# Kernel optimization log

Hardware: AMD Instinct MI355X
Metric: run time of the kernel (lower is better)

The kernel has to match this reference:

```python
"""Hybrid bidirectional encoder block (Hymba-style parallel head groups).

Each layer: sandwich RMSNorm around (a) a token-mixing sub-layer whose single
combined input projection is partitioned between a bidirectional RWKV-7 time
mixer (16 heads x 64) and a Conformer convolution module (1024 channels),
whose outputs are concatenated into one output projection, and (b) a dense
squared-ReLU MLP (4*D_MODEL).

Inputs : x_prompt (BATCH, SEQ, D_MODEL), x_sample (DEC_BATCH, DEC_SEQ, D_MODEL),
         per-layer weights stacked on a leading DEPTH axis.
Outputs: (y_prompt (BATCH, SEQ, D_MODEL), y_sample (DEC_BATCH, DEC_SEQ, D_MODEL)).
"""
import jax, jax.numpy as jnp
from jax import lax

D_MODEL = 2048
BATCH = 2
SEQ = 8192
DEPTH = 1
DEC_BATCH = 1
DEC_SEQ = 8192

D_RWKV = D_MODEL // 2
D_CONV = D_MODEL - D_RWKV
HEAD_DIM = 64
N_HEADS = D_RWKV // HEAD_DIM
DECAY_LORA = 64
AAA_LORA = 64
GATE_LORA = 160
CONV_WIDTH = 31
CONV_HALF = CONV_WIDTH // 2
D_FF = 4 * D_MODEL
RMS_EPS = 1e-6
LN_EPS = 1e-5
GN_EPS = 64e-5
L2_EPS = 1e-12
RWKV_COLS = 3 * D_RWKV + 2 * DECAY_LORA + 2 * AAA_LORA + GATE_LORA
IN_COLS = RWKV_COLS + 2 * D_CONV


def _rms(x, g):
    xf = x.astype(jnp.float32)
    y = xf * lax.rsqrt(jnp.mean(xf * xf, axis=-1, keepdims=True) + RMS_EPS)
    return (y * g.astype(jnp.float32)).astype(x.dtype)


def _centred_shift(z, mu_prev, mu_next):
    zp = jnp.pad(z, ((0, 0), (1, 0), (0, 0)))[:, :-1]
    zn = jnp.pad(z, ((0, 0), (0, 1), (0, 0)))[:, 1:]
    return z + mu_prev * (zp - z) + mu_next * (zn - z)


def _wkv_scan(r, w, k, v, kk, a, reverse):
    B, T, H, N = r.shape

    def step(S, inp):
        r_t, w_t, k_t, v_t, kk_t, a_t = inp
        sa = jnp.einsum('bhvk,bhk->bhv', S, kk_t)
        S = (S * w_t[:, :, None, :]
             - jnp.einsum('bhv,bhk->bhvk', sa, kk_t * a_t)
             + jnp.einsum('bhv,bhk->bhvk', v_t, k_t))
        y = jnp.einsum('bhvk,bhk->bhv', S, r_t)
        return S, y

    xs = tuple(jnp.swapaxes(t, 0, 1) for t in (r, w, k, v, kk, a))
    S0 = jnp.zeros((B, H, N, N), jnp.float32)
    _, y = lax.scan(step, S0, xs, reverse=reverse)
    return jnp.swapaxes(y, 0, 1)


def _heads(t):
    B, T, _ = t.shape
    return t.reshape(B, T, N_HEADS, HEAD_DIM)


def _rwkv_direction(r, k, v, kk, xw, xa, w0, w2, a0, a2, k_a, reverse):
    w_log = -jax.nn.softplus(-(w0 + jnp.tanh(xw) @ w2)) - 0.5
    w = jnp.exp(-jnp.exp(w_log))
    a = jax.nn.sigmoid(a0 + xa @ a2)
    k_mod = k * (1.0 + (a - 1.0) * k_a)
    return _wkv_scan(_heads(r), _heads(w), _heads(k_mod), _heads(v), kk, _heads(a), reverse)


def _layer(x, g_pre_mix, w_in, mu_prev, mu_next, w0_f, w2_f, w0_b, w2_b,
           a0_f, a2_f, a0_b, a2_b, g2, k_k, k_a, r_k, gn_w, gn_b,
           dw_w, dw_b, cln_w, cln_b, w_out, g_post_mix, g_pre_mlp,
           w_up, w_down, g_post_mlp):
    B, T, _ = x.shape
    h = _rms(x, g_pre_mix)
    z = h @ w_in
    z_rwkv = _centred_shift(z[..., :RWKV_COLS], mu_prev, mu_next).astype(jnp.float32)
    z_conv = z[..., RWKV_COLS:]

    o = 0
    r = z_rwkv[..., o:o + D_RWKV]; o += D_RWKV
    k = z_rwkv[..., o:o + D_RWKV]; o += D_RWKV
    v = z_rwkv[..., o:o + D_RWKV]; o += D_RWKV
    xw_f = z_rwkv[..., o:o + DECAY_LORA]; o += DECAY_LORA
    xw_b = z_rwkv[..., o:o + DECAY_LORA]; o += DECAY_LORA
    xa_f = z_rwkv[..., o:o + AAA_LORA]; o += AAA_LORA
    xa_b = z_rwkv[..., o:o + AAA_LORA]; o += AAA_LORA
    xg = z_rwkv[..., o:o + GATE_LORA]

    f32 = lambda t: t.astype(jnp.float32)
    g = jax.nn.sigmoid(xg) @ f32(g2)
    kk = _heads(k * f32(k_k))
    kk = kk / jnp.maximum(jnp.sqrt(jnp.sum(kk * kk, axis=-1, keepdims=True)), L2_EPS)

    y_f = _rwkv_direction(r, k, v, kk, xw_f, xa_f, f32(w0_f), f32(w2_f), f32(a0_f), f32(a2_f), f32(k_a), False)
    y_b = _rwkv_direction(r, k, v, kk, xw_b, xa_b, f32(w0_b), f32(w2_b), f32(a0_b), f32(a2_b), f32(k_a), True)
    y = y_f + y_b

    mu = jnp.mean(y, axis=-1, keepdims=True)
    var = jnp.mean(jnp.square(y - mu), axis=-1, keepdims=True)
    y = ((y - mu) * lax.rsqrt(var + GN_EPS)).reshape(B, T, D_RWKV) * f32(gn_w) + f32(gn_b)
    rh, kh, vh = _heads(r), _heads(k), _heads(v)
    bonus = (jnp.sum(rh * kh * f32(r_k), axis=-1, keepdims=True) * vh).reshape(B, T, D_RWKV)
    o_rwkv = ((y + bonus) * g).astype(x.dtype)

    u = z_conv[..., :D_CONV] * jax.nn.sigmoid(z_conv[..., D_CONV:])
    c = lax.conv_general_dilated(u, dw_w[:, None, :], window_strides=(1,),
                                 padding=((CONV_HALF, CONV_HALF),),
                                 dimension_numbers=('NWC', 'WIO', 'NWC'),
                                 feature_group_count=D_CONV) + dw_b
    cf = c.astype(jnp.float32)
    cm = jnp.mean(cf, axis=-1, keepdims=True)
    cv = jnp.mean(jnp.square(cf - cm), axis=-1, keepdims=True)
    cf = (cf - cm) * lax.rsqrt(cv + LN_EPS) * f32(cln_w) + f32(cln_b)
    o_conv = jax.nn.silu(cf).astype(x.dtype)

    mix = jnp.concatenate([o_rwkv, o_conv], axis=-1) @ w_out
    x = x + _rms(mix, g_post_mix)

    hm = _rms(x, g_pre_mlp)
    ff = jnp.square(jax.nn.relu(hm @ w_up)) @ w_down
    return x + _rms(ff, g_post_mlp)


def _trunk(x, weights):
    for l in range(DEPTH):
        x = _layer(x, *[p[l] for p in weights])
    return x


def setup_inputs(seed: int = 0) -> dict:
    key = jax.random.key(seed)
    ks = jax.random.split(key, 32)
    nrm = lambda k, shape, s: jax.random.normal(k, shape, jnp.float32) * s
    L = DEPTH
    return {
        "x_prompt": nrm(ks[0], (BATCH, SEQ, D_MODEL), 1.0),
        "x_sample": nrm(ks[1], (DEC_BATCH, DEC_SEQ, D_MODEL), 1.0),
        "g_pre_mix": 1.0 + nrm(ks[2], (L, D_MODEL), 0.02),
        "w_in": nrm(ks[3], (L, D_MODEL, IN_COLS), D_MODEL ** -0.5),
        "mu_prev": jax.random.uniform(ks[4], (L, RWKV_COLS), jnp.float32, 0.0, 0.5),
        "mu_next": jax.random.uniform(ks[5], (L, RWKV_COLS), jnp.float32, 0.0, 0.5),
        "w0_f": jax.random.uniform(ks[6], (L, D_RWKV), jnp.float32, -1.5, 0.5),
        "w2_f": nrm(ks[7], (L, DECAY_LORA, D_RWKV), 0.1 * DECAY_LORA ** -0.5),
        "w0_b": jax.random.uniform(ks[8], (L, D_RWKV), jnp.float32, -1.5, 0.5),
        "w2_b": nrm(ks[9], (L, DECAY_LORA, D_RWKV), 0.1 * DECAY_LORA ** -0.5),
        "a0_f": nrm(ks[10], (L, D_RWKV), 0.1),
        "a2_f": nrm(ks[11], (L, AAA_LORA, D_RWKV), 0.1 * AAA_LORA ** -0.5),
        "a0_b": nrm(ks[12], (L, D_RWKV), 0.1),
        "a2_b": nrm(ks[13], (L, AAA_LORA, D_RWKV), 0.1 * AAA_LORA ** -0.5),
        "g2": nrm(ks[14], (L, GATE_LORA, D_RWKV), GATE_LORA ** -0.5),
        "k_k": 0.85 + nrm(ks[15], (L, D_RWKV), 0.02),
        "k_a": 1.0 + nrm(ks[16], (L, D_RWKV), 0.02),
        "r_k": nrm(ks[17], (L, N_HEADS, HEAD_DIM), 0.1),
        "gn_w": 1.0 + nrm(ks[18], (L, D_RWKV), 0.02),
        "gn_b": nrm(ks[19], (L, D_RWKV), 0.01),
        "dw_w": nrm(ks[20], (L, CONV_WIDTH, D_CONV), CONV_WIDTH ** -0.5),
        "dw_b": nrm(ks[21], (L, D_CONV), 0.01),
        "cln_w": 1.0 + nrm(ks[22], (L, D_CONV), 0.02),
        "cln_b": nrm(ks[23], (L, D_CONV), 0.01),
        "w_out": nrm(ks[24], (L, D_MODEL, D_MODEL), D_MODEL ** -0.5),
        "g_post_mix": 1.0 + nrm(ks[25], (L, D_MODEL), 0.02),
        "g_pre_mlp": 1.0 + nrm(ks[26], (L, D_MODEL), 0.02),
        "w_up": nrm(ks[27], (L, D_MODEL, D_FF), D_MODEL ** -0.5),
        "w_down": nrm(ks[28], (L, D_FF, D_MODEL), D_FF ** -0.5),
        "g_post_mlp": 1.0 + nrm(ks[29], (L, D_MODEL), 0.02),
    }


def reference(x_prompt, x_sample, g_pre_mix, w_in, mu_prev, mu_next, w0_f, w2_f,
              w0_b, w2_b, a0_f, a2_f, a0_b, a2_b, g2, k_k, k_a, r_k, gn_w, gn_b,
              dw_w, dw_b, cln_w, cln_b, w_out, g_post_mix, g_pre_mlp, w_up,
              w_down, g_post_mlp):
    weights = (g_pre_mix, w_in, mu_prev, mu_next, w0_f, w2_f, w0_b, w2_b,
               a0_f, a2_f, a0_b, a2_b, g2, k_k, k_a, r_k, gn_w, gn_b,
               dw_w, dw_b, cln_w, cln_b, w_out, g_post_mix, g_pre_mlp,
               w_up, w_down, g_post_mlp)
    y_prompt = _trunk(x_prompt, weights)
    y_sample = _trunk(x_sample, weights)
    return (y_prompt, y_sample)
```

## Files before the change

### kernel.hip

```cpp
#include <hip/hip_runtime.h>
#include <hip/hip_cooperative_groups.h>
#include <cstdio>
#include <cstdint>
namespace cg = cooperative_groups;
namespace pg8 {
#define PG8_LAS __attribute__((address_space(3)))
typedef unsigned short bf16_t;
typedef short bf16x8 __attribute__((ext_vector_type(8)));
typedef float f32x4 __attribute__((ext_vector_type(4)));
typedef unsigned u32x4 __attribute__((ext_vector_type(4)));
constexpr int BM = 256, BK = 64, HALF = 128, HTB = HALF * BK * 2  , STAGE_BYTES = 8 * HTB, NXCD = 8, WGM = 8;

__host__ __device__ __forceinline__ int lds_byte(int r, int c) { const int st = (r >> 4) * 2 + (c >> 5), rr = r & 15, cc = c & 31, ob = rr * 64 + cc * 2; return st * 1024 + (ob ^ (((ob >> 9) & 1) << 5)); }
__host__ __device__ __forceinline__ void stage_rc(int b, int& R, int& C) { const int st = b / 1024, sb = b % 1024, swz = sb ^ (((sb >> 9) & 1) << 5); R = (st >> 1) * 16 + swz / 64; C = (st & 1) * 32 + (swz % 64) / 2; }
__host__ __device__ __forceinline__ int perm32(int rho) { const int n = rho >> 4, i = rho & 15; return 8 * (i >> 2) + 4 * n + (i & 3); }

struct Unit { int pm, pn; };
struct Gemm { const bf16_t* A; const bf16_t* Bt; int M, N, K; };

struct StaticOrder {
    int nM, nN, nwg, G, c;
    __host__ __device__ void init(int M, int N, int G_, int c_) { nM = M / BM; nN = N / BM; nwg = nM * nN; G = G_; c = c_; }
    __host__ __device__ bool next(int i, Unit& u) const {
        const long L = (long)i * G + c; if (L >= nwg) return false;
// ... 211 lines not shown
    const int c = lane & 7;
#pragma unroll
    for (int j = 0; j < 4; ++j) { const int n = (lane >> 3) + 8 * j; const LAS float* s = scr + (8 * c) * 33 + n;
        v4u o; o.x = pk2(s[0 * 33], s[1 * 33]); o.y = pk2(s[2 * 33], s[3 * 33]); o.z = pk2(s[4 * 33], s[5 * 33]); o.w = pk2(s[6 * 33], s[7 * 33]);
        *(v4u*)(WT + (size_t)(dr0 + n) * ldt + k0 + 8 * c) = o; }
    LDS_WAIT(); asm volatile("" ::: "memory");
}
__device__ __forceinline__ void rms_row_bf16(const float* xr_, const float* g, bf16* orow, int lane) {
    const f32x4* xr = (const f32x4*)xr_ + lane; const f32x4* gr = (const f32x4*)g + lane;
    f32x4 v[8]; float s = 0.f;
#pragma unroll
    for (int j = 0; j < 8; ++j) { v[j] = xr[64 * j]; s += (v[j].x * v[j].x + v[j].y * v[j].y) + (v[j].z * v[j].z + v[j].w * v[j].w); }
    const float rstd = 1.f / sqrtf(wave_sum(s) * (1.f / DM) + 1e-6f);
    v2u* o8 = (v2u*)orow + lane;
#pragma unroll
    for (int j = 0; j < 8; ++j) { const f32x4 gg = gr[64 * j]; v2u o; o.x = pk2(v[j].x * rstd * gg.x, v[j].y * rstd * gg.y); o.y = pk2(v[j].z * rstd * gg.z, v[j].w * rstd * gg.w); o8[64 * j] = o; }
}
__device__ __forceinline__ void p0_prologue(const Args& a, LAS unsigned char* lds, int gw, int NGW, int wave, int lane) {
    unsigned char* ws = a.ws;
    LAS float* scr = (LAS float*)(lds + wave * 16384);
    bf16* WIN = (bf16*)(ws + WS_WIN); bf16* WOUT = (bf16*)(ws + WS_WOUT);
    constexpr int I_IN = 32 * 173, I_OUT = 32 * 64, I_S = 32;
    constexpr int NITEMS = I_IN + I_OUT + 4 * I_S;
    for (int it = gw; it < NITEMS; it += NGW) {
        int r = it;
        if (r < I_IN) { const int kb = r / 173, nb = r % 173, sc0 = nb * 32; const int dr0 = sc0 < 3072 ? sc0 : (sc0 < 3488 ? ZC_L + (sc0 - 3072) : ZC_CA + (sc0 - 3488));
            tr_item(a.in[3], 5536, kb * 64, sc0, WIN, DM, dr0, scr, lane); continue; } r -= I_IN;
        if (r < I_OUT) { tr_item(a.in[24], DM, (r / 64) * 64, (r % 64) * 32, WOUT, DM, (r % 64) * 32, scr, lane); continue; } r -= I_OUT;
        { const int which = r / I_S, nb = r % I_S; const float* src = which == 0 ? a.in[7] : which == 1 ? a.in[9] : which == 2 ? a.in[11] : a.in[13];
          bf16* dst = (bf16*)(ws + WS_SMALL + (which == 0 ? SM_W2TF : which == 1 ? SM_W2TB : which == 2 ? SM_A2TF : SM_A2TB));
          tr_item(src, DR, 0, nb * 32, dst, 64, nb * 32, scr, lane); }
    }
    { const int gt = gw * 64 + lane, NGT = NGW * 64;
      v4u zz = {0u, 0u, 0u, 0u}; v4u* zp = (v4u*)(WIN + (size_t)5536 * DM);
      for (int i = gt; i < 96 * DM / 8; i += NGT) zp[i] = zz;
      bf16* G2T = (bf16*)(ws + WS_SMALL + SM_G2T); const float* g2 = a.in[14];
      for (int i = gt; i < 160 * 1024; i += NGT) { const int k = i >> 10, n = i & 1023; G2T[n * 160 + k] = (bf16)f2bf(g2[i]); } }
    bf16* H = (bf16*)(ws + WS_H);
    for (int m = gw; m < NTOK; m += NGW) rms_row_bf16(xrow(a, m), a.in[2], H + (size_t)m * DM, lane);
}
__device__ __forceinline__ void p0_mlp_weights(const Args& a, LAS unsigned char* lds, int gw, int NGW, int wave, int lane) {
    unsigned char* ws = a.ws;
    LAS float* scr = (LAS float*)(lds + wave * 16384);
    bf16* WUP = (bf16*)(ws + WS_WUP); bf16* WDN = (bf16*)(ws + WS_WDN);
    constexpr int I_UP = 32 * 256, I_DN = 128 * 64;
    for (int it = gw; it < I_UP + I_DN; it += NGW) {
        int r = it;
        if (r < I_UP) { tr_item(a.in[27], DFF, (r / 256) * 64, (r % 256) * 32, WUP, DM, (r % 256) * 32, scr, lane); continue; } r -= I_UP;
        tr_item(a.in[28], DM, (r / 64) * 64, (r % 64) * 32, WDN, DFF, (r % 64) * 32, scr, lane);
    }
}

__device__ __forceinline__ void shift_phase(const Args& a, int gw, int NGW, int lane) {
    unsigned char* ws = a.ws;
    const bf16* Z = (const bf16*)(ws + WS_ZM);
    bf16* RS = (bf16*)((unsigned char*)a.out + OUT_RS); bf16* KS = (bf16*)((unsigned char*)a.out + OUT_KS);
    bf16* VS = (bf16*)((unsigned char*)a.out + OUT_VS); bf16* KK = (bf16*)((unsigned char*)a.out + OUT_KK);
    bf16* XL = (bf16*)(ws + WS_XL); bf16* XG = (bf16*)(ws + WS_XG); float* BONUS = (float*)(ws + WS_BONUS);
    const float* mup = a.in[4]; const float* mun = a.in[5]; const float* k_k = a.in[15]; const float* r_k = a.in[17];
    const int hp2 = lane >> 5, n2 = (lane & 31) * 2;
    for (int m = gw; m < NTOK; m += NGW) {
        const int t = m & (SEQ - 1); const bool hp = t > 0, hn = t < SEQ - 1;
        const bf16* z0 = Z + (size_t)m * ZMLD; const bf16* zp = z0 - ZMLD; const bf16* zn = z0 + ZMLD;
#pragma unroll 2
        for (int hh = 0; hh < 8; ++hh) {
            const int c = (hh * 2 + hp2) * 64 + n2;
            float s[3][2];
#pragma unroll
            for (int ar = 0; ar < 3; ++ar) { const int col = ar * 1024 + c;
                const unsigned zc = *(const unsigned*)(z0 + col); const unsigned zpv = hp ? *(const unsigned*)(zp + col) : 0u; const unsigned znv = hn ? *(const unsigned*)(zn + col) : 0u;
                const f32x2 mp = *(const f32x2*)(mup + col), mn = *(const f32x2*)(mun + col);
                const float x0 = lo2f(zc), x1 = hi2f(zc);
                s[ar][0] = x0 + mp.x * (lo2f(zpv) - x0) + mn.x * (lo2f(znv) - x0);
                s[ar][1] = x1 + mp.y * (hi2f(zpv) - x1) + mn.y * (hi2f(znv) - x1); }
            const f32x2 kkw = *(const f32x2*)(k_k + c), rkw = *(const f32x2*)(r_k + c);
            const float kr0 = s[1][0] * kkw.x, kr1 = s[1][1] * kkw.y;
            float ss = kr0 * kr0 + kr1 * kr1, bs = s[0][0] * s[1][0] * rkw.x + s[0][1] * s[1][1] * rkw.y;
#pragma unroll
            for (int o = 1; o < 32; o <<= 1) { ss += __shfl_xor(ss, o); bs += __shfl_xor(bs, o); }
            const float inv = 1.f / fmaxf(sqrtf(ss), 1e-12f);
            const size_t o = (size_t)m * DR + c;
            *(unsigned*)(RS + o) = pk2(s[0][0], s[0][1]); *(unsigned*)(KS + o) = pk2(s[1][0], s[1][1]);
            *(unsigned*)(VS + o) = pk2(s[2][0], s[2][1]); *(unsigned*)(KK + o) = pk2(kr0 * inv, kr1 * inv);
            if ((lane & 31) == 0) BONUS[m * 16 + hh * 2 + hp2] = bs;
        }
#pragma unroll
        for (int p = 0; p < 7; ++p) { const int j = p * 64 + lane;
            if (j < 416) { const int col = ZM_L + j, og = 3072 + j;
                const float x0 = lo2f(z0[col]); const float xp = hp ? lo2f(zp[col]) : 0.f; const float xn = hn ? lo2f(zn[col]) : 0.f;
                const float sv = x0 + mup[og] * (xp - x0) + mun[og] * (xn - x0);
                if (j < 128) XL[(size_t)m * 256 + j] = (bf16)f2bf(ftanh(sv));
                else if (j < 256) XL[(size_t)m * 256 + j] = (bf16)f2bf(sv);
                else XG[(size_t)m * 160 + (j - 256)] = (bf16)f2bf(fsigmoid(sv)); } }
    }
}

#define TR_STAGE(D_, N_) { const bool up_ = (lane & (D_)) != 0; _Pragma("unroll") for (int i_ = 0; i_ < (N_) / 2; ++i_) { \
    const float keep_ = up_ ? vals[i_ + (N_) / 2] : vals[i_]; const float send_ = up_ ? vals[i_] : vals[i_ + (N_) / 2]; vals[i_] = keep_ + __shfl_xor(send_, (D_)); } }
__device__ __forceinline__ void conv_phase(const Args& a, unsigned char* lds, int tid, int wave, int lane, int u0, int ustride) {
    unsigned char* ws = a.ws;
    const bf16* Z = (const bf16*)(ws + WS_ZC); bf16* MIXIN = (bf16*)(ws + WS_H);
    h2* utile = (h2*)lds;
    float* part = (float*)(lds + 126976);
    f32x2* stats = (f32x2*)(lds + 126976 + 2048);
    const float* dw_w = a.in[20]; const float* dw_b = a.in[21]; const float* cln_w = a.in[22]; const float* cln_b = a.in[23];
    const int cp = tid;
    for (int unit = u0; unit < NTOK / 32; unit += ustride) {
        const int m0 = unit * 32, t0 = m0 & (SEQ - 1);
        for (int idx = tid; idx < 62 * 512; idx += 512) { const int row = idx >> 9, c2 = idx & 511; const int t = t0 - 15 + row;
            h2 u = {(_Float16)0.f, (_Float16)0.f};
            if (t >= 0 && t < SEQ) { const bf16* zr = Z + (size_t)(m0 - 15 + row) * ZCLD; const unsigned za = *(const unsigned*)(zr + 2 * c2), zb = *(const unsigned*)(zr + 1024 + 2 * c2);
                u.x = (_Float16)(lo2f(za) * fsigmoid(lo2f(zb))); u.y = (_Float16)(hi2f(za) * fsigmoid(hi2f(zb))); }
            utile[idx] = u; }
        __syncthreads();
        f32x2 w[31];
#pragma unroll
        for (int j = 0; j < 31; ++j) w[j] = *(const f32x2*)(dw_w + j * 1024 + 2 * cp);
        const f32x2 bias = *(const f32x2*)(dw_b + 2 * cp);
        f32x2 out[32];
#pragma unroll
        for (int tb = 0; tb < 4; ++tb) {
            f32x2 acc[8];
#pragma unroll
            for (int o = 0; o < 8; ++o) acc[o] = bias;
#pragma unroll
            for (int jj = 0; jj < 38; ++jj) { const h2 uh = utile[(tb * 8 + jj) * 512 + cp]; const f32x2 u = {(float)uh.x, (float)uh.y};
#pragma unroll
                for (int o = 0; o < 8; ++o) { const int j = jj - o; if (j >= 0 && j < 31) acc[o] = u * w[j] + acc[o]; } }
#pragma unroll
            for (int o = 0; o < 8; ++o) out[tb * 8 + o] = acc[o];
            asm volatile("" ::: "memory");
        }
        float vals[64];
#pragma unroll
        for (int t = 0; t < 32; ++t) { vals[2 * t] = out[t].x + out[t].y; vals[2 * t + 1] = out[t].x * out[t].x + out[t].y * out[t].y; }
        TR_STAGE(32, 64) TR_STAGE(16, 32) TR_STAGE(8, 16) TR_STAGE(4, 8) TR_STAGE(2, 4) TR_STAGE(1, 2)
        part[wave * 64 + lane] = vals[0];
        __syncthreads();
        if (tid < 32) { float s = 0.f, q = 0.f;
#pragma unroll
            for (int wv = 0; wv < 8; ++wv) { s += part[wv * 64 + 2 * tid]; q += part[wv * 64 + 2 * tid + 1]; }
            const float mean = s * (1.f / 1024.f); const float var = q * (1.f / 1024.f) - mean * mean;
            stats[tid] = (f32x2){mean, 1.f / sqrtf(var + 1e-5f)}; }
        __syncthreads();
        const f32x2 lw = *(const f32x2*)(cln_w + 2 * cp), lb = *(const f32x2*)(cln_b + 2 * cp);
#pragma unroll
        for (int t = 0; t < 32; ++t) { const f32x2 st = stats[t];
            const float y0 = (out[t].x - st.x) * st.y * lw.x + lb.x, y1 = (out[t].y - st.x) * st.y * lw.y + lb.y;
            *(unsigned*)(MIXIN + (size_t)(m0 + t) * DM + DR + 2 * cp) = pk2(y0 * fsigmoid(y0), y1 * fsigmoid(y1)); }
        __syncthreads();
    }
}

constexpr int SC_LD = 68, SC_ARR = 32 * SC_LD, SC_ARR4 = SC_ARR / 4, SC_BUF = (5 * SC_ARR + SC_LD) * 4;
struct ScanOps { f32x4 q0, q1, a0, a1, m0, m1, r0, r1; float vv; };
__device__ __forceinline__ void ld_ops(ScanOps& o, const float* cb, int i, int ks, int rr) {
    const f32x4* p = (const f32x4*)(cb + i * SC_LD + ks * 8);
    o.q0 = p[0]; o.q1 = p[1]; o.a0 = p[SC_ARR4]; o.a1 = p[SC_ARR4 + 1]; o.m0 = p[2 * SC_ARR4]; o.m1 = p[2 * SC_ARR4 + 1]; o.r0 = p[3 * SC_ARR4]; o.r1 = p[3 * SC_ARR4 + 1];
    o.vv = cb[4 * SC_ARR + i * SC_LD + rr];
}
__device__ __forceinline__ void scan_phase(const Args& a, unsigned char* lds, int wave, int lane) {
    if (blockIdx.x >= 192) {
        const int wi = blockIdx.x - 192, nw = gridDim.x - 192;
        conv_phase(a, lds, threadIdx.x, wave, lane, wi, nw);
        p0_mlp_weights(a, (LAS unsigned char*)lds, wi * NWAVES + wave, nw * NWAVES, wave, lane);
        return;
    }
    unsigned char* ws = a.ws;
    const int scan = blockIdx.x >> 1, half = blockIdx.x & 1, dir = scan & 1, sh = scan >> 1, seq = sh >> 4, h = sh & 15;
    const size_t row0 = (size_t)seq * SEQ;
    const bf16* RS = (const bf16*)((unsigned char*)a.out + OUT_RS); const bf16* KS = (const bf16*)((unsigned char*)a.out + OUT_KS);
    const bf16* VS = (const bf16*)((unsigned char*)a.out + OUT_VS); const bf16* KK = (const bf16*)((unsigned char*)a.out + OUT_KK);
    const bf16* XL = (const bf16*)(ws + WS_XL);
    float* Y = (float*)(ws + (dir ? WS_YB : WS_YF));
    constexpr int NCH = SEQ / 32;
    const int ks = lane & 7, rr = half * 32 + (wave & 3) * 8 + (lane >> 3);
    f32x2 S0 = {0.f, 0.f}, S1 = S0, S2 = S0, S3 = S0;
    float* ybase = Y + row0 * DR + h * 64 + rr;
    const int pw = wave & 3, fr = lane & 15, fq = lane >> 4, cl = pw * 16 + fq * 4, gcol = h * 64 + cl;
    bf16x8 Bw0, Bw1, Ba0, Ba1; f32x4 w0v, a0v, kav;
    {
        const bf16* W2T = (const bf16*)(ws + WS_SMALL + (dir ? SM_W2TB : SM_W2TF)); const bf16* A2T = (const bf16*)(ws + WS_SMALL + (dir ? SM_A2TB : SM_A2TF));
        const size_t bo = (size_t)(h * 64 + pw * 16 + fr) * 64 + fq * 8;
        Bw0 = *(const bf16x8*)(W2T + bo); Bw1 = *(const bf16x8*)(W2T + bo + 32); Ba0 = *(const bf16x8*)(A2T + bo); Ba1 = *(const bf16x8*)(A2T + bo + 32);
        w0v = *(const f32x4*)((dir ? a.in[8] : a.in[6]) + gcol); a0v = *(const f32x4*)((dir ? a.in[12] : a.in[10]) + gcol); kav = *(const f32x4*)(a.in[16] + gcol);
    }
    for (int c = 0; c <= NCH; ++c) {
        if (wave >= 4) {
            if (c < NCH) {
                float* cb = (float*)(lds + (c & 1) * SC_BUF);
                f32x4 off = {0.f, 0.f, 0.f, 0.f};
#pragma unroll
                for (int mt = 0; mt < 2; ++mt) {
                    const int i = mt * 16 + fr, step = c * 32 + i, t = dir ? (SEQ - 1 - step) : step; const size_t m = row0 + t;
                    const bf16* xl = XL + m * 256 + dir * 64 + fq * 8;
                    const bf16x8 At0 = *(const bf16x8*)(xl), At1 = *(const bf16x8*)(xl + 32), Aa0 = *(const bf16x8*)(xl + 128), Aa1 = *(const bf16x8*)(xl + 160);
                    const size_t go = m * DR + gcol;
                    const v2u r4 = *(const v2u*)(RS + go), k4 = *(const v2u*)(KS + go), v4 = *(const v2u*)(VS + go), q4 = *(const v2u*)(KK + go);
                    f32x4 aw = {0.f, 0.f, 0.f, 0.f}, aa = aw;
                    aw = __builtin_amdgcn_mfma_f32_16x16x32_bf16(Bw0, At0, aw, 0, 0, 0); aw = __builtin_amdgcn_mfma_f32_16x16x32_bf16(Bw1, At1, aw, 0, 0, 0);
                    aa = __builtin_amdgcn_mfma_f32_16x16x32_bf16(Ba0, Aa0, aa, 0, 0, 0); aa = __builtin_amdgcn_mfma_f32_16x16x32_bf16(Ba1, Aa1, aa, 0, 0, 0);
                    const f32x4 rv = {lo2f(r4.x), hi2f(r4.x), lo2f(r4.y), hi2f(r4.y)}, kv = {lo2f(k4.x), hi2f(k4.x), lo2f(k4.y), hi2f(k4.y)};
                    const f32x4 vv = {lo2f(v4.x), hi2f(v4.x), lo2f(v4.y), hi2f(v4.y)}, qv = {lo2f(q4.x), hi2f(q4.x), lo2f(q4.y), hi2f(q4.y)};
                    f32x4 lw, cum, av, pm1, pin, pp;
#pragma unroll
                    for (int j = 0; j < 4; ++j) {
                        lw[j] = -0.87500596f * fsigmoid(w0v[j] + aw[j]); av[j] = fsigmoid(a0v[j] + aa[j]);
                        float x = lw[j]; x += dppf<0x111>(x); x += dppf<0x112>(x); x += dppf<0x114>(x); x += dppf<0x118>(x);
                        cum[j] = x + off[j];
                        pm1[j] = __builtin_amdgcn_exp2f(cum[j] - lw[j]); pin[j] = __builtin_amdgcn_exp2f(-cum[j]); pp[j] = __builtin_amdgcn_exp2f(cum[j]);
                    }
                    if (mt == 0) {
#pragma unroll
                        for (int j = 0; j < 4; ++j) off[j] = __shfl(cum[j], (lane & 48) | 15);
                    }
                    f32x4* dst = (f32x4*)(cb + i * SC_LD + cl);
                    dst[0] = qv * pm1; dst[SC_ARR4] = qv * av * pin; dst[2 * SC_ARR4] = kv * (1.f + (av - 1.f) * kav) * pin; dst[3 * SC_ARR4] = rv * pp; dst[4 * SC_ARR4] = vv;
                    if (i == 31) *(f32x4*)(cb + 5 * SC_ARR + cl) = pp;
                }
            }
        } else if (c > 0) {
            const float* cb = (const float*)(lds + ((c - 1) & 1) * SC_BUF);
            const int cbase = (c - 1) * 32;
            ScanOps o[3]; ld_ops(o[0], cb, 0, ks, rr); ld_ops(o[1], cb, 1, ks, rr);
#pragma unroll
            for (int g = 0; g < 4; ++g) {
                float ysel = 0.f;
#pragma unroll
                for (int j = 0; j < 8; ++j) {
                    const int i = g * 8 + j;
                    if (i + 2 < 32) ld_ops(o[(i + 2) % 3], cb, i + 2, ks, rr);
                    const ScanOps& x = o[i % 3];
                    f32x2 acc = S0 * x.q0.xy, acc2 = S1 * x.q0.zw; acc = S2 * x.q1.xy + acc; acc2 = S3 * x.q1.zw + acc2; acc = acc + acc2;
                    const float sa = red8(acc.x + acc.y);
                    const f32x2 sav = {sa, sa}, vv2 = {x.vv, x.vv};
                    S0 = vv2 * x.m0.xy + S0; S1 = vv2 * x.m0.zw + S1; S2 = vv2 * x.m1.xy + S2; S3 = vv2 * x.m1.zw + S3;
                    S0 = S0 - sav * x.a0.xy; S1 = S1 - sav * x.a0.zw; S2 = S2 - sav * x.a1.xy; S3 = S3 - sav * x.a1.zw;
                    f32x2 yq = S0 * x.r0.xy, yq2 = S1 * x.r0.zw; yq = S2 * x.r1.xy + yq; yq2 = S3 * x.r1.zw + yq2; yq = yq + yq2;
                    const float y = red8(yq.x + yq.y);
                    ysel = (ks == j) ? y : ysel;
                }
                const int step = cbase + g * 8 + ks, t = dir ? (SEQ - 1 - step) : step;
                ybase[(size_t)t * DR] = ysel;
            }
            const f32x4* pe = (const f32x4*)(cb + 5 * SC_ARR + ks * 8);
            const f32x4 pe0 = pe[0], pe1 = pe[1];
            S0 = S0 * pe0.xy; S1 = S1 * pe0.zw; S2 = S2 * pe1.xy; S3 = S3 * pe1.zw;
        }
        __syncthreads();
    }
}

__device__ __forceinline__ void post_phase(const Args& a, int wave, int lane) {
    unsigned char* ws = a.ws;
    const bf16* XG = (const bf16*)(ws + WS_XG); const bf16* G2T = (const bf16*)(ws + WS_SMALL + SM_G2T);
    const float* YF = (const float*)(ws + WS_YF); const float* YB = (const float*)(ws + WS_YB); const float* BONUS = (const float*)(ws + WS_BONUS);
    const bf16* VS = (const bf16*)((unsigned char*)a.out + OUT_VS); bf16* MIXIN = (bf16*)(ws + WS_H);
    const float* gn_w = a.in[18]; const float* gn_b = a.in[19];
    const int fr = lane & 15, fq = lane >> 4, n0 = wave * 128;
    for (int unit = blockIdx.x; unit < NTOK / 32; unit += gridDim.x) {
        const int m0 = unit * 32;
        f32x4 acc[2][8];
#pragma unroll
        for (int mt = 0; mt < 2; ++mt)
#pragma unroll
            for (int nt = 0; nt < 8; ++nt) acc[mt][nt] = (f32x4){0.f, 0.f, 0.f, 0.f};
#pragma unroll
        for (int kq = 0; kq < 5; ++kq) {
            bf16x8 A[2];
#pragma unroll
            for (int mt = 0; mt < 2; ++mt) A[mt] = *(const bf16x8*)(XG + (size_t)(m0 + mt * 16 + fr) * 160 + kq * 32 + fq * 8);
#pragma unroll
            for (int nt = 0; nt < 8; ++nt) { const bf16x8 B = *(const bf16x8*)(G2T + (size_t)(n0 + nt * 16 + fr) * 160 + kq * 32 + fq * 8);
#pragma unroll
                for (int mt = 0; mt < 2; ++mt) acc[mt][nt] = __builtin_amdgcn_mfma_f32_16x16x32_bf16(B, A[mt], acc[mt][nt], 0, 0, 0); }
        }
#pragma unroll
        for (int mt = 0; mt < 2; ++mt) { const size_t m = (size_t)(m0 + mt * 16 + fr);
#pragma unroll
            for (int hh = 0; hh < 2; ++hh) { const int hd = wave * 2 + hh;
                f32x4 y[4]; float s = 0.f;
#pragma unroll
                for (int q = 0; q < 4; ++q) { const size_t o = m * DR + n0 + (hh * 4 + q) * 16 + fq * 4; y[q] = *(const f32x4*)(YF + o) + *(const f32x4*)(YB + o); s += (y[q].x + y[q].y) + (y[q].z + y[q].w); }
                s += __shfl_xor(s, 16); s += __shfl_xor(s, 32);
                const float mean = s * (1.f / 64.f); float ss = 0.f;
#pragma unroll
                for (int q = 0; q < 4; ++q) { y[q] = y[q] - mean; ss += (y[q].x * y[q].x + y[q].y * y[q].y) + (y[q].z * y[q].z + y[q].w * y[q].w); }
                ss += __shfl_xor(ss, 16); ss += __shfl_xor(ss, 32);
                const float rstd = 1.f / sqrtf(ss * (1.f / 64.f) + 64e-5f); const float bs = BONUS[m * 16 + hd];
#pragma unroll
                for (int q = 0; q < 4; ++q) { const int c = n0 + (hh * 4 + q) * 16 + fq * 4; const f32x4 gw4 = *(const f32x4*)(gn_w + c), gb4 = *(const f32x4*)(gn_b + c);
                    const v2u v4 = *(const v2u*)(VS + m * DR + c); const f32x4 vv = {lo2f(v4.x), hi2f(v4.x), lo2f(v4.y), hi2f(v4.y)};
                    const f32x4 o = (y[q] * rstd * gw4 + gb4 + bs * vv) * acc[mt][hh * 4 + q];
                    v2u ov; ov.x = pk2(o.x, o.y); ov.y = pk2(o.z, o.w); *(v2u*)(MIXIN + m * DM + c) = ov; }
            }
        }
    }
}

__device__ __forceinline__ void mid_rows(const Args& a, int gw, int NGW, int lane) {
    unsigned char* ws = a.ws; const bf16* MIX = (const bf16*)(ws + WS_MIX); bf16* H = (bf16*)(ws + WS_H);
    const f32x4* g1 = (const f32x4*)a.in[25] + lane; const f32x4* g2 = (const f32x4*)a.in[26] + lane;
    for (int m = gw; m < NTOK; m += NGW) {
        const v2u* mr = (const v2u*)(MIX + (size_t)m * DM) + lane; const f32x4* xr = (const f32x4*)xrow(a, m) + lane;
        f32x4 v[8], xv[8]; float s = 0.f;
#pragma unroll
        for (int j = 0; j < 8; ++j) xv[j] = __builtin_nontemporal_load(xr + 64 * j);
#pragma unroll
        for (int j = 0; j < 8; ++j) { const v2u u = __builtin_nontemporal_load(mr + 64 * j); v[j] = (f32x4){lo2f(u.x), hi2f(u.x), lo2f(u.y), hi2f(u.y)}; s += (v[j].x * v[j].x + v[j].y * v[j].y) + (v[j].z * v[j].z + v[j].w * v[j].w); }
        const float rstd = 1.f / sqrtf(wave_sum(s) * (1.f / DM) + 1e-6f); float s1 = 0.f;
        f32x4* orow = (f32x4*)(a.out + (size_t)m * DM) + lane;
#pragma unroll
        for (int j = 0; j < 8; ++j) { v[j] = xv[j] + v[j] * rstd * g1[64 * j]; orow[64 * j] = v[j]; s1 += (v[j].x * v[j].x + v[j].y * v[j].y) + (v[j].z * v[j].z + v[j].w * v[j].w); }
        const float rstd1 = 1.f / sqrtf(wave_sum(s1) * (1.f / DM) + 1e-6f);
        v2u* hr = (v2u*)(H + (size_t)m * DM) + lane;
#pragma unroll
        for (int j = 0; j < 8; ++j) { const f32x4 gg = g2[64 * j]; v2u o; o.x = pk2(v[j].x * rstd1 * gg.x, v[j].y * rstd1 * gg.y); o.y = pk2(v[j].z * rstd1 * gg.z, v[j].w * rstd1 * gg.w); hr[64 * j] = o; }
    }
}
__device__ __forceinline__ void final_rows(const Args& a, int gw, int NGW, int lane) {
    unsigned char* ws = a.ws; const bf16* FF = (const bf16*)(ws + WS_FF);
    const f32x4* g1 = (const f32x4*)a.in[29] + lane;
    for (int m = gw; m < NTOK; m += NGW) {
        const v2u* mr = (const v2u*)(FF + (size_t)m * DM) + lane;
        f32x4* orow = (f32x4*)(a.out + (size_t)m * DM) + lane;
        f32x4 v[8], xv[8]; float s = 0.f;
#pragma unroll
        for (int j = 0; j < 8; ++j) xv[j] = orow[64 * j];
#pragma unroll
        for (int j = 0; j < 8; ++j) { const v2u u = __builtin_nontemporal_load(mr + 64 * j); v[j] = (f32x4){lo2f(u.x), hi2f(u.x), lo2f(u.y), hi2f(u.y)}; s += (v[j].x * v[j].x + v[j].y * v[j].y) + (v[j].z * v[j].z + v[j].w * v[j].w); }
        const float rstd = 1.f / sqrtf(wave_sum(s) * (1.f / DM) + 1e-6f);
#pragma unroll
        for (int j = 0; j < 8; ++j) __builtin_nontemporal_store(xv[j] + v[j] * rstd * g1[64 * j], orow + 64 * j);
    }
}

typedef GAS unsigned gu32;
#define XB_TMO      128
#define XB_XCNT(j)  (256  + 64 * (j))
#define XB_XSUB(j)  (1280 + 64 * (j))
#define XB_XGEN(j)  (2304 + 64 * (j))
#define XB_TOP      3328
#define XB_TOPGEN   3392
#define XCD_BAR_WORDS 3456
#define XB_SPIN_CAP (1u << 18)

__device__ __forceinline__ unsigned xb_ld(unsigned* p)              { return __hip_atomic_load(p, __ATOMIC_RELAXED, __HIP_MEMORY_SCOPE_AGENT); }
__device__ __forceinline__ unsigned xb_add(unsigned* p, unsigned v) { return __hip_atomic_fetch_add(p, v, __ATOMIC_RELAXED, __HIP_MEMORY_SCOPE_AGENT); }
__device__ __forceinline__ unsigned xb_xcc_id() { return (unsigned)__builtin_amdgcn_s_getreg((3 << 11) | 20) & 0xFu; }
#define XB_SPIN(cond, bar) do { unsigned _sp = 0; while (cond) { __builtin_amdgcn_s_sleep(1); \
    if ((++_sp & 255u) == 0u) { if (xb_ld(&(bar)[XB_TMO])) break; if (_sp > XB_SPIN_CAP) { atomicAdd(&(bar)[XB_TMO], 1u); break; } } } } while (0)

struct XcdBarrier {
    unsigned* bar; unsigned x;
    volatile LAS unsigned* st;
};

__device__ __forceinline__ XcdBarrier xcd_barrier_post(unsigned* bar, volatile LAS unsigned* st) {
    XcdBarrier b; b.bar = bar; b.x = xb_xcc_id(); b.st = st;
    if (threadIdx.x == 0) (void)xb_add(&bar[XB_XCNT(b.x)], 1u);
    return b;
}
__device__ __forceinline__ void xcd_barrier_complete(unsigned* bar, unsigned x, unsigned& nloc, unsigned& nx) {
    const unsigned G = gridDim.x * gridDim.y * gridDim.z;
    unsigned sum, cnt, mine, sp = 0u;
    for (;;) {
        sum = 0u; cnt = 0u; mine = 0u;
#pragma unroll
        for (unsigned j = 0; j < 16; ++j) { const unsigned c = xb_ld(&bar[XB_XCNT(j)]); sum += c; cnt += (c > 0u) ? 1u : 0u; mine = (j == x) ? c : mine; }
        if (sum == G) break;
        __builtin_amdgcn_s_sleep(1);
        if ((++sp & 255u) == 0u) { if (xb_ld(&bar[XB_TMO])) break; if (sp > XB_SPIN_CAP) { atomicAdd(&bar[XB_TMO], 1u); break; } }
    }
    nloc = mine > 0u ? mine : 1u; nx = cnt > 0u ? cnt : 1u;
}

__device__ __forceinline__ void xcd_barrier(const XcdBarrier& b) {
    asm volatile("s_waitcnt vmcnt(0)" ::: "memory");
    __syncthreads();
    if (threadIdx.x == 0) {
        unsigned* bar = b.bar;
        __builtin_amdgcn_s_waitcnt(0);
        unsigned nloc = b.st[0], nx = b.st[1];
        if (nloc == 0u) { xcd_barrier_complete(bar, b.x, nloc, nx); b.st[0] = nloc; b.st[1] = nx; }
        const unsigned old = xb_add(&bar[XB_XSUB(b.x)], 1u);
        const unsigned gen = old / nloc;
        if (old + 1u == (gen + 1u) * nloc) {
            __builtin_amdgcn_fence(__ATOMIC_RELEASE, "agent");
            asm volatile("s_waitcnt vmcnt(0)" ::: "memory");
            const unsigned og = xb_add(&bar[XB_TOP], 1u);
            const unsigned tg = og / nx;
            if (og + 1u == (tg + 1u) * nx) xb_add(&bar[XB_TOPGEN], 1u);
            else XB_SPIN(xb_ld(&bar[XB_TOPGEN]) == tg, bar);
            __builtin_amdgcn_fence(__ATOMIC_ACQUIRE, "agent");
            xb_add(&bar[XB_XGEN(b.x)], 1u);
            asm volatile("s_waitcnt vmcnt(0)" ::: "memory");
        } else {
            XB_SPIN(xb_ld(&bar[XB_XGEN(b.x)]) == gen, bar);
            __builtin_amdgcn_fence(__ATOMIC_ACQUIRE, "agent");
            asm volatile("s_waitcnt vmcnt(0)" ::: "memory");
        }
    }
    __syncthreads();
// ... 100 lines not shown
```

Before: 3.606 ms.

## Rewrite RWKV-7 scan as chunked MFMA formulation with triangular solve per chunk

Replaces the per-step sequential FP32 state recurrence with a chunk-parallel form. Within each 32-step chunk, intra-chunk interactions are built as MFMA matrix products of bf16 operands, the sa vectors come from a small triangular solve, and the state is advanced once per chunk. Each scan now uses one workgroup instead of two, which frees more blocks for the conv/MLP side work, and prep for the next chunk is overlapped with the current solve. The state and intermediates are held in bf16, which risks lower accuracy, and the triangular solve remains serial in its dependency chain.

```diff
diff --git a/kernel.hip b/kernel.hip
--- a/kernel.hip
+++ b/kernel.hip
@@ -387,32 +387,64 @@
     }
 }
 
-constexpr int SC_LD = 68, SC_ARR = 32 * SC_LD, SC_ARR4 = SC_ARR / 4, SC_BUF = (5 * SC_ARR + SC_LD) * 4;
-struct ScanOps { f32x4 q0, q1, a0, a1, m0, m1, r0, r1; float vv; };
-__device__ __forceinline__ void ld_ops(ScanOps& o, const float* cb, int i, int ks, int rr) {
-    const f32x4* p = (const f32x4*)(cb + i * SC_LD + ks * 8);
-    o.q0 = p[0]; o.q1 = p[1]; o.a0 = p[SC_ARR4]; o.a1 = p[SC_ARR4 + 1]; o.m0 = p[2 * SC_ARR4]; o.m1 = p[2 * SC_ARR4 + 1]; o.r0 = p[3 * SC_ARR4]; o.r1 = p[3 * SC_ARR4 + 1];
-    o.vv = cb[4 * SC_ARR + i * SC_LD + rr];
-}
+constexpr int CK_LDK = 72, CK_LDI = 40, CK_LDF = 36;
+constexpr int PB_Q = 0, PB_R = PB_Q + 32 * CK_LDK * 2, PB_A = PB_R + 32 * CK_LDK * 2, PB_M = PB_A + 32 * CK_LDK * 2;
+constexpr int PB_AT = PB_M + 32 * CK_LDK * 2, PB_MT = PB_AT + 64 * CK_LDI * 2, PB_VT = PB_MT + 64 * CK_LDI * 2;
+constexpr int PB_PEND = PB_VT + 64 * CK_LDI * 2, PB_AQT = PB_PEND + 256;
+constexpr int PB_MQT = PB_AQT + 32 * CK_LDF * 4, PB_ART = PB_MQT + 32 * CK_LDI * 2, PB_MRT = PB_ART + 32 * CK_LDI * 2;
+constexpr int PB_BYTES = PB_MRT + 32 * CK_LDI * 2;
+constexpr int SB_S0 = 2 * PB_BYTES, SB_RHS = SB_S0 + 64 * CK_LDK * 2, SB_SA = SB_RHS + 64 * CK_LDF * 4, SB_END = SB_SA + 64 * CK_LDI * 2;
+static_assert(SB_END <= 131072 && (PB_BYTES % 16) == 0, "scan LDS map");
+struct PrepRegs { bf16x8 At0, At1, Aa0, Aa1; v2u r4, k4, v4, q4; };
+template <int TB> __device__ __forceinline__ void solve_block(float (&sac)[8], const float (&rh)[32], const float* cq, f32x4 (&cur)[16], f32x4 (&nxt)[16], int q) {
+    constexpr bool HI = TB >= 2;
+    if (TB + 1 < 4) {
+#pragma unroll
+        for (int u = 0; u < 8; ++u) { nxt[2 * u] = *(const f32x4*)(cq + ((TB + 1) * 8 + u) * CK_LDF); if (TB + 1 >= 2) nxt[2 * u + 1] = *(const f32x4*)(cq + ((TB + 1) * 8 + u) * CK_LDF + 4); }
+    }
+#pragma unroll
+    for (int u = 0; u < 8; ++u) {
+        const int t = TB * 8 + u; const int nj = (t + 3) / 4;
+        const f32x4 c0 = cur[2 * u]; const f32x4 c1 = HI ? cur[2 * u + 1] : c0;
+        float p0 = 0.f, p1 = 0.f;
+        if (nj > 0) p0 = sac[0] * c0.x; if (nj > 1) p1 = sac[1] * c0.y; if (nj > 2) p0 += sac[2] * c0.z; if (nj > 3) p1 += sac[3] * c0.w;
+        if (nj > 4) p0 += sac[4] * c1.x; if (nj > 5) p1 += sac[5] * c1.y; if (nj > 6) p0 += sac[6] * c1.z; if (nj > 7) p1 += sac[7] * c1.w;
+        float p = p0 + p1; p += dppf<0xB1>(p); p += dppf<0x4E>(p);
+        const float x = rh[t] - p;
+        sac[t >> 2] = ((t & 3) == q) ? x : sac[t >> 2];
+    }
+#pragma unroll
+    for (int u = 0; u < 8; ++u) asm volatile("" : "+v"(sac[u]));
+    if (TB + 1 < 4) {
+#pragma unroll
+        for (int u = 0; u < 8; ++u) { asm volatile("" : "+v"(nxt[2 * u])); if (TB + 1 >= 2) asm volatile("" : "+v"(nxt[2 * u + 1])); }
+    }
+}
+__device__ __forceinline__ f32x4 mma_nt(f32x4 acc, const bf16* A, int lda, const bf16* B, int ldb, int nk32, int fr, int fq) {
+    for (int ks = 0; ks < nk32; ++ks) { const bf16x8 av = *(const bf16x8*)(A + fr * lda + ks * 32 + fq * 8); const bf16x8 bv = *(const bf16x8*)(B + fr * ldb + ks * 32 + fq * 8);
+        acc = __builtin_amdgcn_mfma_f32_16x16x32_bf16(av, bv, acc, 0, 0, 0); }
+    return acc;
+}
+#define LBAR() do { asm volatile("s_waitcnt lgkmcnt(0)" ::: "memory"); __builtin_amdgcn_s_barrier(); asm volatile("" ::: "memory"); } while (0)
 __device__ __forceinline__ void scan_phase(const Args& a, unsigned char* lds, int wave, int lane) {
-    if (blockIdx.x >= 192) {
-        const int wi = blockIdx.x - 192, nw = gridDim.x - 192;
+    if (blockIdx.x >= 96) {
+        const int wi = blockIdx.x - 96, nw = gridDim.x - 96;
         conv_phase(a, lds, threadIdx.x, wave, lane, wi, nw);
         p0_mlp_weights(a, (LAS unsigned char*)lds, wi * NWAVES + wave, nw * NWAVES, wave, lane);
         return;
     }
     unsigned char* ws = a.ws;
-    const int scan = blockIdx.x >> 1, half = blockIdx.x & 1, dir = scan & 1, sh = scan >> 1, seq = sh >> 4, h = sh & 15;
+    const int scan = blockIdx.x, dir = scan & 1, sh = scan >> 1, seq = sh >> 4, h = sh & 15;
     const size_t row0 = (size_t)seq * SEQ;
     const bf16* RS = (const bf16*)((unsigned char*)a.out + OUT_RS); const bf16* KS = (const bf16*)((unsigned char*)a.out + OUT_KS);
     const bf16* VS = (const bf16*)((unsigned char*)a.out + OUT_VS); const bf16* KK = (const bf16*)((unsigned char*)a.out + OUT_KK);
     const bf16* XL = (const bf16*)(ws + WS_XL);
     float* Y = (float*)(ws + (dir ? WS_YB : WS_YF));
     constexpr int NCH = SEQ / 32;
-    const int ks = lane & 7, rr = half * 32 + (wave & 3) * 8 + (lane >> 3);
-    f32x2 S0 = {0.f, 0.f}, S1 = S0, S2 = S0, S3 = S0;
-    float* ybase = Y + row0 * DR + h * 64 + rr;
-    const int pw = wave & 3, fr = lane & 15, fq = lane >> 4, cl = pw * 16 + fq * 4, gcol = h * 64 + cl;
+    const int tid = threadIdx.x, fr = lane & 15, fq = lane >> 4;
+    bf16* S0b = (bf16*)(lds + SB_S0); float* RHS = (float*)(lds + SB_RHS); bf16* SAb = (bf16*)(lds + SB_SA);
+    for (int i = tid; i < SB_END / 4; i += NWAVES * 64) ((unsigned*)lds)[i] = 0u;
+    const int pw = wave & 3, cl = pw * 16 + fq * 4, gcol = h * 64 + cl;
     bf16x8 Bw0, Bw1, Ba0, Ba1; f32x4 w0v, a0v, kav;
     {
         const bf16* W2T = (const bf16*)(ws + WS_SMALL + (dir ? SM_W2TB : SM_W2TF)); const bf16* A2T = (const bf16*)(ws + WS_SMALL + (dir ? SM_A2TB : SM_A2TF));
@@ -420,70 +452,110 @@
         Bw0 = *(const bf16x8*)(W2T + bo); Bw1 = *(const bf16x8*)(W2T + bo + 32); Ba0 = *(const bf16x8*)(A2T + bo); Ba1 = *(const bf16x8*)(A2T + bo + 32);
         w0v = *(const f32x4*)((dir ? a.in[8] : a.in[6]) + gcol); a0v = *(const f32x4*)((dir ? a.in[12] : a.in[10]) + gcol); kav = *(const f32x4*)(a.in[16] + gcol);
     }
-    for (int c = 0; c <= NCH; ++c) {
-        if (wave >= 4) {
-            if (c < NCH) {
-                float* cb = (float*)(lds + (c & 1) * SC_BUF);
-                f32x4 off = {0.f, 0.f, 0.f, 0.f};
-#pragma unroll
-                for (int mt = 0; mt < 2; ++mt) {
-                    const int i = mt * 16 + fr, step = c * 32 + i, t = dir ? (SEQ - 1 - step) : step; const size_t m = row0 + t;
-                    const bf16* xl = XL + m * 256 + dir * 64 + fq * 8;
-                    const bf16x8 At0 = *(const bf16x8*)(xl), At1 = *(const bf16x8*)(xl + 32), Aa0 = *(const bf16x8*)(xl + 128), Aa1 = *(const bf16x8*)(xl + 160);
-                    const size_t go = m * DR + gcol;
-                    const v2u r4 = *(const v2u*)(RS + go), k4 = *(const v2u*)(KS + go), v4 = *(const v2u*)(VS + go), q4 = *(const v2u*)(KK + go);
-                    f32x4 aw = {0.f, 0.f, 0.f, 0.f}, aa = aw;
-                    aw = __builtin_amdgcn_mfma_f32_16x16x32_bf16(Bw0, At0, aw, 0, 0, 0); aw = __builtin_amdgcn_mfma_f32_16x16x32_bf16(Bw1, At1, aw, 0, 0, 0);
-                    aa = __builtin_amdgcn_mfma_f32_16x16x32_bf16(Ba0, Aa0, aa, 0, 0, 0); aa = __builtin_amdgcn_mfma_f32_16x16x32_bf16(Ba1, Aa1, aa, 0, 0, 0);
-                    const f32x4 rv = {lo2f(r4.x), hi2f(r4.x), lo2f(r4.y), hi2f(r4.y)}, kv = {lo2f(k4.x), hi2f(k4.x), lo2f(k4.y), hi2f(k4.y)};
-                    const f32x4 vv = {lo2f(v4.x), hi2f(v4.x), lo2f(v4.y), hi2f(v4.y)}, qv = {lo2f(q4.x), hi2f(q4.x), lo2f(q4.y), hi2f(q4.y)};
-                    f32x4 lw, cum, av, pm1, pin, pp;
-#pragma unroll
-                    for (int j = 0; j < 4; ++j) {
-                        lw[j] = -0.87500596f * fsigmoid(w0v[j] + aw[j]); av[j] = fsigmoid(a0v[j] + aa[j]);
-                        float x = lw[j]; x += dppf<0x111>(x); x += dppf<0x112>(x); x += dppf<0x114>(x); x += dppf<0x118>(x);
-                        cum[j] = x + off[j];
-                        pm1[j] = __builtin_amdgcn_exp2f(cum[j] - lw[j]); pin[j] = __builtin_amdgcn_exp2f(-cum[j]); pp[j] = __builtin_amdgcn_exp2f(cum[j]);
-                    }
-                    if (mt == 0) {
-#pragma unroll
-                        for (int j = 0; j < 4; ++j) off[j] = __shfl(cum[j], (lane & 48) | 15);
-                    }
-                    f32x4* dst = (f32x4*)(cb + i * SC_LD + cl);
-                    dst[0] = qv * pm1; dst[SC_ARR4] = qv * av * pin; dst[2 * SC_ARR4] = kv * (1.f + (av - 1.f) * kav) * pin; dst[3 * SC_ARR4] = rv * pp; dst[4 * SC_ARR4] = vv;
-                    if (i == 31) *(f32x4*)(cb + 5 * SC_ARR + cl) = pp;
-                }
-            }
-        } else if (c > 0) {
-            const float* cb = (const float*)(lds + ((c - 1) & 1) * SC_BUF);
-            const int cbase = (c - 1) * 32;
-            ScanOps o[3]; ld_ops(o[0], cb, 0, ks, rr); ld_ops(o[1], cb, 1, ks, rr);
-#pragma unroll
-            for (int g = 0; g < 4; ++g) {
-                float ysel = 0.f;
-#pragma unroll
-                for (int j = 0; j < 8; ++j) {
-                    const int i = g * 8 + j;
-                    if (i + 2 < 32) ld_ops(o[(i + 2) % 3], cb, i + 2, ks, rr);
-                    const ScanOps& x = o[i % 3];
-                    f32x2 acc = S0 * x.q0.xy, acc2 = S1 * x.q0.zw; acc = S2 * x.q1.xy + acc; acc2 = S3 * x.q1.zw + acc2; acc = acc + acc2;
-                    const float sa = red8(acc.x + acc.y);
-                    const f32x2 sav = {sa, sa}, vv2 = {x.vv, x.vv};
-                    S0 = vv2 * x.m0.xy + S0; S1 = vv2 * x.m0.zw + S1; S2 = vv2 * x.m1.xy + S2; S3 = vv2 * x.m1.zw + S3;
-                    S0 = S0 - sav * x.a0.xy; S1 = S1 - sav * x.a0.zw; S2 = S2 - sav * x.a1.xy; S3 = S3 - sav * x.a1.zw;
-                    f32x2 yq = S0 * x.r0.xy, yq2 = S1 * x.r0.zw; yq = S2 * x.r1.xy + yq; yq2 = S3 * x.r1.zw + yq2; yq = yq + yq2;
-                    const float y = red8(yq.x + yq.y);
-                    ysel = (ks == j) ? y : ysel;
-                }
-                const int step = cbase + g * 8 + ks, t = dir ? (SEQ - 1 - step) : step;
-                ybase[(size_t)t * DR] = ysel;
-            }
-            const f32x4* pe = (const f32x4*)(cb + 5 * SC_ARR + ks * 8);
-            const f32x4 pe0 = pe[0], pe1 = pe[1];
-            S0 = S0 * pe0.xy; S1 = S1 * pe0.zw; S2 = S2 * pe1.xy; S3 = S3 * pe1.zw;
-        }
-        __syncthreads();
-    }
+    const int rt = wave >> 1, tt = wave & 1;
+    f32x4 Sacc0 = {0.f, 0.f, 0.f, 0.f}, Sacc1 = Sacc0;
+#define PREP_LOAD(P, C, MT) do { const int st_ = (C) * 32 + (MT) * 16 + fr, t_ = dir ? (SEQ - 1 - st_) : st_; const size_t m_ = row0 + t_; \
+        const bf16* xl_ = XL + m_ * 256 + dir * 64 + fq * 8; P.At0 = *(const bf16x8*)(xl_); P.At1 = *(const bf16x8*)(xl_ + 32); P.Aa0 = *(const bf16x8*)(xl_ + 128); P.Aa1 = *(const bf16x8*)(xl_ + 160); \
+        const size_t go_ = m_ * DR + gcol; P.r4 = *(const v2u*)(RS + go_); P.k4 = *(const v2u*)(KS + go_); P.v4 = *(const v2u*)(VS + go_); P.q4 = *(const v2u*)(KK + go_); } while (0)
+#define PREP_A1(C, PBB) do { \
+        bf16* Qb_ = (bf16*)((PBB) + PB_Q); bf16* Rb_ = (bf16*)((PBB) + PB_R); bf16* Ab_ = (bf16*)((PBB) + PB_A); bf16* Mb_ = (bf16*)((PBB) + PB_M); \
+        bf16* Atb_ = (bf16*)((PBB) + PB_AT); bf16* Mtb_ = (bf16*)((PBB) + PB_MT); bf16* Vtb_ = (bf16*)((PBB) + PB_VT); float* PEND_ = (float*)((PBB) + PB_PEND); \
+        f32x4 off = {0.f, 0.f, 0.f, 0.f}; \
+        _Pragma("unroll") for (int mt = 0; mt < 2; ++mt) { \
+            const int i = mt * 16 + fr; PrepRegs& P = pc[mt]; \
+            f32x4 aw = {0.f, 0.f, 0.f, 0.f}, aa = aw; \
+            aw = __builtin_amdgcn_mfma_f32_16x16x32_bf16(Bw0, P.At0, aw, 0, 0, 0); aw = __builtin_amdgcn_mfma_f32_16x16x32_bf16(Bw1, P.At1, aw, 0, 0, 0); \
+            aa = __builtin_amdgcn_mfma_f32_16x16x32_bf16(Ba0, P.Aa0, aa, 0, 0, 0); aa = __builtin_amdgcn_mfma_f32_16x16x32_bf16(Ba1, P.Aa1, aa, 0, 0, 0); \
+            const v2u r4 = P.r4, k4 = P.k4, v4 = P.v4, q4 = P.q4; \
+            if ((C) + 1 < NCH) PREP_LOAD(P, (C) + 1, mt); \
+            const f32x4 rv = {lo2f(r4.x), hi2f(r4.x), lo2f(r4.y), hi2f(r4.y)}, kv = {lo2f(k4.x), hi2f(k4.x), lo2f(k4.y), hi2f(k4.y)}; \
+            const f32x4 qv = {lo2f(q4.x), hi2f(q4.x), lo2f(q4.y), hi2f(q4.y)}; \
+            f32x4 lw, cum, av, pm1, pin, pp; \
+            _Pragma("unroll") for (int j = 0; j < 4; ++j) { \
+                lw[j] = -0.87500596f * fsigmoid(w0v[j] + aw[j]); av[j] = fsigmoid(a0v[j] + aa[j]); \
+                float x = lw[j]; x += dppf<0x111>(x); x += dppf<0x112>(x); x += dppf<0x114>(x); x += dppf<0x118>(x); \
+                cum[j] = x + off[j]; \
+                pm1[j] = __builtin_amdgcn_exp2f(cum[j] - lw[j]); pin[j] = __builtin_amdgcn_exp2f(-cum[j]); pp[j] = __builtin_amdgcn_exp2f(cum[j]); } \
+            if (mt == 0) { _Pragma("unroll") for (int j = 0; j < 4; ++j) off[j] = __shfl(cum[j], (lane & 48) | 15); } \
+            const f32x4 qt = qv * pm1, at = qv * av * pin, mtv = kv * (1.f + (av - 1.f) * kav) * pin, rtv = rv * pp; \
+            v2u o; \
+            o.x = pk2(qt[0], qt[1]); o.y = pk2(qt[2], qt[3]); *(v2u*)(Qb_ + i * CK_LDK + cl) = o; \
+            o.x = pk2(rtv[0], rtv[1]); o.y = pk2(rtv[2], rtv[3]); *(v2u*)(Rb_ + i * CK_LDK + cl) = o; \
+            o.x = pk2(at[0], at[1]); o.y = pk2(at[2], at[3]); *(v2u*)(Ab_ + i * CK_LDK + cl) = o; \
+            o.x = pk2(mtv[0], mtv[1]); o.y = pk2(mtv[2], mtv[3]); *(v2u*)(Mb_ + i * CK_LDK + cl) = o; \
+            _Pragma("unroll") for (int j = 0; j < 4; ++j) { Atb_[(cl + j) * CK_LDI + i] = (bf16)f2bf(-at[j]); Mtb_[(cl + j) * CK_LDI + i] = (bf16)f2bf(mtv[j]); } \
+            Vtb_[(cl + 0) * CK_LDI + i] = (bf16)(v4.x & 0xffffu); Vtb_[(cl + 1) * CK_LDI + i] = (bf16)(v4.x >> 16); Vtb_[(cl + 2) * CK_LDI + i] = (bf16)(v4.y & 0xffffu); Vtb_[(cl + 3) * CK_LDI + i] = (bf16)(v4.y >> 16); \
+            if (i == 31) *(f32x4*)(PEND_ + cl) = pp; } } while (0)
+#define PREP_A2(PBB) do { \
+        const bf16* Qb_ = (const bf16*)((PBB) + PB_Q); const bf16* Rb_ = (const bf16*)((PBB) + PB_R); const bf16* Ab_ = (const bf16*)((PBB) + PB_A); const bf16* Mb_ = (const bf16*)((PBB) + PB_M); \
+        const int mtx = wave & 3; const bf16* At_ = (mtx < 2 ? Qb_ : Rb_); const bf16* Bt_ = ((mtx & 1) ? Mb_ : Ab_); \
+        const bool incl = mtx >= 2; const float sgn = (mtx == 2) ? -1.f : 1.f; \
+        float* Aqt_ = (float*)((PBB) + PB_AQT); bf16* Ob_ = (bf16*)((PBB) + (mtx == 1 ? PB_MQT : (mtx == 2 ? PB_ART : PB_MRT))); \
+        _Pragma("unroll") for (int pass = 0; pass < 2; ++pass) { \
+            if (wave >= 4 && pass == 1) break; \
+            const int tj = wave >= 4 ? 1 : pass, ij = wave >= 4 ? 0 : pass; \
+            const f32x4 d = mma_nt((f32x4){0.f, 0.f, 0.f, 0.f}, At_ + tj * 16 * CK_LDK, CK_LDK, Bt_ + ij * 16 * CK_LDK, CK_LDK, 2, fr, fq); \
+            const int ii = ij * 16 + fr; \
+            if (mtx == 0) { _Pragma("unroll") for (int rg = 0; rg < 4; ++rg) { const int t = tj * 16 + fq * 4 + rg; Aqt_[t * CK_LDF + (ii & 3) * 8 + (ii >> 2)] = (ii < t) ? d[rg] : 0.f; } } \
+            else { _Pragma("unroll") for (int rg = 0; rg < 4; ++rg) { const int t = tj * 16 + fq * 4 + rg; const bool keep = incl ? (ii <= t) : (ii < t); Ob_[t * CK_LDI + ii] = (bf16)f2bf(keep ? sgn * d[rg] : 0.f); } } } } while (0)
+    PrepRegs pc[2];
+    if (wave >= 4) { PREP_LOAD(pc[0], 0, 0); PREP_LOAD(pc[1], 0, 1); }
+    __syncthreads();
+    if (wave >= 4) PREP_A1(0, lds);
+    LBAR();
+    PREP_A2(lds);
+    LBAR();
+    for (int c = 0; c < NCH; ++c) {
+        unsigned char* pb = lds + (c & 1) * PB_BYTES; unsigned char* pbn = lds + ((c + 1) & 1) * PB_BYTES;
+        const bf16* Qb = (const bf16*)(pb + PB_Q); const bf16* Rb = (const bf16*)(pb + PB_R);
+        const bf16* Atb = (const bf16*)(pb + PB_AT); const bf16* Mtb = (const bf16*)(pb + PB_MT); const bf16* Vtb = (const bf16*)(pb + PB_VT);
+        const float* PEND = (const float*)(pb + PB_PEND); const float* Aqt = (const float*)(pb + PB_AQT);
+        const bf16* Mqtb = (const bf16*)(pb + PB_MQT); const bf16* Artb = (const bf16*)(pb + PB_ART); const bf16* Mrtb = (const bf16*)(pb + PB_MRT);
+        f32x4 yacc;
+        {
+            const bf16* S0r = S0b + rt * 16 * CK_LDK; const bf16* Vtr = Vtb + rt * 16 * CK_LDI;
+            f32x4 racc = mma_nt((f32x4){0.f, 0.f, 0.f, 0.f}, S0r, CK_LDK, Qb + tt * 16 * CK_LDK, CK_LDK, 2, fr, fq);
+            racc = mma_nt(racc, Vtr, CK_LDI, Mqtb + tt * 16 * CK_LDI, CK_LDI, 1, fr, fq);
+            yacc = mma_nt((f32x4){0.f, 0.f, 0.f, 0.f}, S0r, CK_LDK, Rb + tt * 16 * CK_LDK, CK_LDK, 2, fr, fq);
+            yacc = mma_nt(yacc, Vtr, CK_LDI, Mrtb + tt * 16 * CK_LDI, CK_LDI, 1, fr, fq);
+#pragma unroll
+            for (int rg = 0; rg < 4; ++rg) RHS[(rt * 16 + fq * 4 + rg) * CK_LDF + tt * 16 + fr] = racc[rg];
+        }
+        LBAR();
+        if (wave < 4) {
+            const int srow = wave * 16 + (lane >> 2), q = lane & 3;
+            float sac[8], rh[32];
+#pragma unroll
+            for (int u = 0; u < 8; ++u) { const f32x4 v = *(const f32x4*)(RHS + srow * CK_LDF + u * 4); rh[4 * u] = v.x; rh[4 * u + 1] = v.y; rh[4 * u + 2] = v.z; rh[4 * u + 3] = v.w; sac[u] = 0.f; }
+            const float* cq = Aqt + q * 8;
+            f32x4 ca[16], cb[16];
+#pragma unroll
+            for (int u = 0; u < 8; ++u) ca[2 * u] = *(const f32x4*)(cq + u * CK_LDF);
+            solve_block<0>(sac, rh, cq, ca, cb, q); solve_block<1>(sac, rh, cq, cb, ca, q); solve_block<2>(sac, rh, cq, ca, cb, q); solve_block<3>(sac, rh, cq, cb, ca, q);
+#pragma unroll
+            for (int j = 0; j < 8; ++j) SAb[srow * CK_LDI + 4 * j + q] = (bf16)f2bf(sac[j]);
+        } else if (wave >= 4) {
+            if (c + 1 < NCH) PREP_A1(c + 1, pbn);
+        }
+        LBAR();
+        {
+            const bf16* SAr = SAb + rt * 16 * CK_LDI; const bf16* Vtr = Vtb + rt * 16 * CK_LDI;
+            yacc = mma_nt(yacc, SAr, CK_LDI, Artb + tt * 16 * CK_LDI, CK_LDI, 1, fr, fq);
+            const int step = c * 32 + tt * 16 + fr, t = dir ? (SEQ - 1 - step) : step;
+            *(f32x4*)(Y + (row0 + t) * DR + h * 64 + rt * 16 + fq * 4) = yacc;
+            Sacc0 = mma_nt(Sacc0, Vtr, CK_LDI, Mtb + (2 * tt) * 16 * CK_LDI, CK_LDI, 1, fr, fq); Sacc0 = mma_nt(Sacc0, SAr, CK_LDI, Atb + (2 * tt) * 16 * CK_LDI, CK_LDI, 1, fr, fq);
+            Sacc1 = mma_nt(Sacc1, Vtr, CK_LDI, Mtb + (2 * tt + 1) * 16 * CK_LDI, CK_LDI, 1, fr, fq); Sacc1 = mma_nt(Sacc1, SAr, CK_LDI, Atb + (2 * tt + 1) * 16 * CK_LDI, CK_LDI, 1, fr, fq);
+            const float pe0 = PEND[(2 * tt) * 16 + fr], pe1 = PEND[(2 * tt + 1) * 16 + fr];
+            Sacc0 = Sacc0 * pe0; Sacc1 = Sacc1 * pe1;
+#pragma unroll
+            for (int rg = 0; rg < 4; ++rg) { S0b[(rt * 16 + fq * 4 + rg) * CK_LDK + (2 * tt) * 16 + fr] = (bf16)f2bf(Sacc0[rg]); S0b[(rt * 16 + fq * 4 + rg) * CK_LDK + (2 * tt + 1) * 16 + fr] = (bf16)f2bf(Sacc1[rg]); }
+            if (c + 1 < NCH) PREP_A2(pbn);
+        }
+        LBAR();
+    }
+#undef PREP_LOAD
+#undef PREP_A1
+#undef PREP_A2
 }
 
 __device__ __forceinline__ void post_phase(const Args& a, int wave, int lane) {
```

New measurement: 3.312 ms. -8.2%, faster.
